# Kernel optimization log

Hardware: AMD Instinct MI355X
Metric: run time of the kernel (lower is better)

The kernel has to match this reference:

```python
import jax
import jax.numpy as jnp
from jax import lax
import numpy as np

D_MODEL = 2048
BATCH = 4
SEQ = 2048
DEPTH = 4
DEC_BATCH = 8
DEC_SEQ = 4
PAST_LEN = 16384

W_A = D_MODEL // 4
CONV_K = 31
HD_B = 128
W_B = D_MODEL // 4
HB = W_B // HD_B
DIL_CONFIGS = ((128, 1), (512, 4), (2048, 16))
N_DIL = len(DIL_CONFIGS)
Q_BLOCK = 128
W_C = D_MODEL // 2
HC = 4
DV_C = W_C // HC
DK_C = DV_C // 2
RET_CHUNK = 128
D_MIX = W_A + W_B + W_C
D_IN = 2 * W_A + 3 * N_DIL * W_B + 2 * HC * DK_C + 2 * W_C
D_FF = 4 * D_MODEL
ROPE_THETA = 10000.0
ALPHA = (2 * DEPTH) ** 0.25
BETA = (8 * DEPTH) ** -0.25
LN_EPS = 1e-5
NEG_INF = -1e30


def layer_norm(x, g=None, b=None):
    x32 = x.astype(jnp.float32)
    mu = x32.mean(-1, keepdims=True)
    var = jnp.square(x32 - mu).mean(-1, keepdims=True)
    y = (x32 - mu) * lax.rsqrt(var + LN_EPS)
    if g is not None:
        y = y * g.astype(jnp.float32) + b.astype(jnp.float32)
    return y.astype(x.dtype)


def rope(x, pos):
    half = x.shape[-1] // 2
    inv = ROPE_THETA ** (-jnp.arange(half, dtype=jnp.float32) / half)
    ang = pos.astype(jnp.float32)[:, None] * inv[None, :]
    cos = jnp.cos(ang)[:, None, :]
    sin = jnp.sin(ang)[:, None, :]
    x32 = x.astype(jnp.float32)
    x1, x2 = x32[..., :half], x32[..., half:]
    return jnp.concatenate([x1 * cos - x2 * sin, x2 * cos + x1 * sin], axis=-1).astype(x.dtype)


def split_proj(z):
    sizes = (W_A, W_A, N_DIL * W_B, N_DIL * W_B, N_DIL * W_B, HC * DK_C, HC * DK_C, W_C, W_C)
    return jnp.split(z, np.cumsum(sizes)[:-1].tolist(), axis=-1)


def project_heads(z, pos):
    a, ga, qb, kb, vb, qc, kc, vc, gc = split_proj(z)
    B_, T = z.shape[0], z.shape[1]
    u = a * jax.nn.sigmoid(ga)
    qb = rope(qb.reshape(B_, T, N_DIL * HB, HD_B), pos).reshape(B_, T, N_DIL, HB, HD_B)
    kb = rope(kb.reshape(B_, T, N_DIL * HB, HD_B), pos).reshape(B_, T, N_DIL, HB, HD_B)
    vb = vb.reshape(B_, T, N_DIL, HB, HD_B)
    qc = rope(qc.reshape(B_, T, HC, DK_C), pos).astype(jnp.float32)
    kc = rope(kc.reshape(B_, T, HC, DK_C), pos).astype(jnp.float32) * (DK_C ** -0.5)
    vc = vc.reshape(B_, T, HC, DV_C).astype(jnp.float32)
    return u, qb, kb, vb, qc, kc, vc, gc


def causal_dwconv(u_ext, w, b):
    y = lax.conv_general_dilated(u_ext, w[:, None, :].astype(u_ext.dtype), (1,), 'VALID',
                                 dimension_numbers=('NWC', 'WIO', 'NWC'),
                                 feature_group_count=u_ext.shape[-1])
    return y + b


def conv_tail(y, g, b):
    return jax.nn.silu(layer_norm(y, g, b))


def dilated_prompt(q, k, v, window, dil):
    B_, T, H, hd = q.shape
    nw = window // dil
    S = T // dil
    nblk = -(-S // Q_BLOCK)
    nprev = -(-nw // Q_BLOCK)
    pad_r = nblk * Q_BLOCK - S

    def streams(x):
        return x.reshape(B_, S, dil, H, hd).transpose(0, 2, 1, 3, 4)

    qs = jnp.pad(streams(q), ((0, 0), (0, 0), (0, pad_r), (0, 0), (0, 0)))
    qs = qs.reshape(B_, dil, nblk, Q_BLOCK, H, hd)

    def key_blocks(x):
        xp = jnp.pad(streams(x), ((0, 0), (0, 0), (nprev * Q_BLOCK, pad_r), (0, 0), (0, 0)))
        xp = xp.reshape(B_, dil, nblk + nprev, Q_BLOCK, H, hd)
        return jnp.concatenate([xp[:, :, j:j + nblk] for j in range(nprev + 1)], axis=3)

    kbk, vbk = key_blocks(k), key_blocks(v)
    qi = jnp.arange(Q_BLOCK)
    ki = jnp.arange((nprev + 1) * Q_BLOCK)
    blk = jnp.arange(nblk)
    k_idx = blk[:, None, None] * Q_BLOCK + ki[None, None, :] - nprev * Q_BLOCK
    dist = (qi[None, :, None] + nprev * Q_BLOCK) - ki[None, None, :]
    mask = (dist >= 0) & (dist <= nw) & (k_idx >= 0)
    s = jnp.einsum('bgnqhd,bgnkhd->bgnhqk', qs, kbk).astype(jnp.float32) * (hd ** -0.5)
    s = jnp.where(mask[None, None, :, None], s, NEG_INF)
    m = s.max(-1, keepdims=True)
    p = jnp.exp(s - m)
    den = p.sum(-1, keepdims=True)
    o = jnp.einsum('bgnhqk,bgnkhd->bgnqhd', p / den, vbk.astype(jnp.float32))
    lse = (m + jnp.log(den))[..., 0]
    o = o.reshape(B_, dil, nblk * Q_BLOCK, H, hd)[:, :, :S].transpose(0, 2, 1, 3, 4).reshape(B_, T, H, hd)
    lse = lse.transpose(0, 1, 2, 4, 3).reshape(B_, dil, nblk * Q_BLOCK, H)[:, :, :S]
    lse = lse.transpose(0, 2, 1, 3).reshape(B_, T, H)
    return o.astype(q.dtype), lse


def dilated_sample(q, k_all, v_all, window, dil):
    Tn, hd = q.shape[1], q.shape[-1]
    L = k_all.shape[1] - Tn
    nw = window // dil
    idx = L + jnp.arange(Tn)[:, None] - dil * jnp.arange(nw + 1)[None, :]
    valid = idx >= 0
    idx = jnp.maximum(idx, 0)
    kg = k_all[:, idx]
    vg = v_all[:, idx]
    s = jnp.einsum('bqhd,bqjhd->bhqj', q, kg).astype(jnp.float32) * (hd ** -0.5)
    s = jnp.where(valid[None, None], s, NEG_INF)
    m = s.max(-1, keepdims=True)
    p = jnp.exp(s - m)
    den = p.sum(-1, keepdims=True)
    o = jnp.einsum('bhqj,bqjhd->bqhd', p / den, vg.astype(jnp.float32))
    lse = (m + jnp.log(den))[..., 0].transpose(0, 2, 1)
    return o.astype(q.dtype), lse


def merge_dilations(outs, lses):
    wts = jax.nn.softmax(jnp.stack(lses, 0), axis=0)
    o = jnp.einsum('gbth,gbthd->bthd', wts, jnp.stack(outs, 0).astype(jnp.float32))
    return o.reshape(o.shape[0], o.shape[1], W_B).astype(outs[0].dtype)


def retention_log_decay():
    return jnp.log1p(-jnp.exp2(-5.0 - jnp.arange(HC, dtype=jnp.float32)))


def retention_chunk(S, q, k, v, log_gamma):
    C = q.shape[1]
    n = jnp.arange(C, dtype=jnp.float32)
    diff = n[:, None] - n[None, :]
    decay = jnp.where(diff >= 0, jnp.exp(log_gamma[:, None, None] * jnp.maximum(diff, 0.0)), 0.0)
    inner = jnp.exp(log_gamma[None, :] * (n[:, None] + 1.0))
    kdec = jnp.exp(log_gamma[None, :] * (C - 1.0 - n[:, None]))
    cdec = jnp.exp(log_gamma * C)
    sc = jnp.einsum('bnhd,bmhd->bhnm', q, k) * decay[None]
    o = jnp.einsum('bhnm,bmhe->bnhe', sc, v) + jnp.einsum('bnhd,bhde->bnhe', q, S) * inner[None, :, :, None]
    S_new = S * cdec[None, :, None, None] + jnp.einsum('bmhd,bmhe->bhde', k * kdec[None, :, :, None], v)
    return S_new, o


def retention_prompt(q, k, v, log_gamma):
    B_, T = q.shape[0], q.shape[1]
    nc = T // RET_CHUNK

    def to_chunks(x):
        return x.reshape(B_, nc, RET_CHUNK, x.shape[2], x.shape[3]).swapaxes(0, 1)

    S0 = jnp.zeros((B_, HC, DK_C, DV_C), jnp.float32)
    S, o = lax.scan(lambda St, inp: retention_chunk(St, inp[0], inp[1], inp[2], log_gamma),
                    S0, (to_chunks(q), to_chunks(k), to_chunks(v)))
    o = o.swapaxes(0, 1).reshape(B_, T, HC, DV_C)
    return o, S


def retention_out(o, gate):
    B_, T = o.shape[0], o.shape[1]
    gn = layer_norm(o).reshape(B_, T, W_C)
    return jax.nn.silu(gate) * gn.astype(gate.dtype)


def mix_prompt(z, pos, conv_w_l, conv_b_l, conv_g_l, conv_beta_l, log_gamma):
    u, qb, kb, vb, qc, kc, vc, gc = project_heads(z, pos)
    T = z.shape[1]
    u_ext = jnp.pad(u, ((0, 0), (CONV_K - 1, 0), (0, 0)))
    ya = conv_tail(causal_dwconv(u_ext, conv_w_l, conv_b_l), conv_g_l, conv_beta_l)
    outs, lses, wins = [], [], []
    for g, (window, dil) in enumerate(DIL_CONFIGS):
        o, lse = dilated_prompt(qb[:, :, g], kb[:, :, g], vb[:, :, g], window, dil)
        outs.append(o)
        lses.append(lse)
        L = min(window, T)
        wins.append(jnp.stack([kb[:, T - L:, g], vb[:, T - L:, g]], axis=2))
    yb = merge_dilations(outs, lses)
    oc, S = retention_prompt(qc, kc, vc, log_gamma)
    yc = retention_out(oc, gc)
    y = jnp.concatenate([ya, yb, yc], axis=-1)
    return y, (u_ext[:, T:], wins, S)


def mix_sample(z, pos, conv_buf, win_bufs, S, conv_w_l, conv_b_l, conv_g_l, conv_beta_l, log_gamma):
    u, qb, kb, vb, qc, kc, vc, gc = project_heads(z, pos)
    Tn = z.shape[1]
    u_ext = jnp.concatenate([conv_buf.astype(u.dtype), u], axis=1)
    ya = conv_tail(causal_dwconv(u_ext, conv_w_l, conv_b_l), conv_g_l, conv_beta_l)
    outs, lses, wins = [], [], []
    for g, (window, dil) in enumerate(DIL_CONFIGS):
        buf = win_bufs[g].astype(kb.dtype)
        k_all = jnp.concatenate([buf[:, :, 0], kb[:, :, g]], axis=1)
        v_all = jnp.concatenate([buf[:, :, 1], vb[:, :, g]], axis=1)
        o, lse = dilated_sample(qb[:, :, g], k_all, v_all, window, dil)
        outs.append(o)
        lses.append(lse)
        wins.append(jnp.stack([k_all[:, Tn:], v_all[:, Tn:]], axis=2))
    yb = merge_dilations(outs, lses)
    S_new, oc = retention_chunk(S.astype(jnp.float32), qc, kc, vc, log_gamma)
    yc = retention_out(oc, gc)
    y = jnp.concatenate([ya, yb, yc], axis=-1)
    return y, (u_ext[:, Tn:], wins, S_new)


def decoder_layer(x, c, mix_fn, w_ada_l, b_ada_l, w_in_l, w_o_l, ln1_g_l, ln1_b_l,
                  w_up_l, w_down_l, ln2_g_l, ln2_b_l):
    mod = jax.nn.silu(c) @ w_ada_l + b_ada_l
    sh1, sc1, g1, sh2, sc2, g2 = jnp.split(mod, 6, axis=-1)
    h = x * (1.0 + sc1[:, None]) + sh1[:, None]
    y, states = mix_fn(h @ w_in_l)
    x = layer_norm(ALPHA * x + g1[:, None] * (y @ w_o_l), ln1_g_l, ln1_b_l)
    h = x * (1.0 + sc2[:, None]) + sh2[:, None]
    f = jnp.square(jax.nn.relu(h @ w_up_l)) @ w_down_l
    x = layer_norm(ALPHA * x + g2[:, None] * f, ln2_g_l, ln2_b_l)
    return x, states


def setup_inputs(seed: int = 0) -> dict:
    key = jax.random.key(seed)
    ks = jax.random.split(key, 24)

    def nrm(k, shape, scale=1.0):
        return jax.random.normal(k, shape, jnp.float32) * scale

    win_len = [min(w, PAST_LEN) for w, _ in DIL_CONFIGS]
    return {
        'x_prompt': nrm(ks[0], (BATCH, SEQ, D_MODEL)),
        'x_sample': nrm(ks[1], (DEC_BATCH, DEC_SEQ, D_MODEL)),
        'cache_conv': nrm(ks[2], (DEPTH, DEC_BATCH, CONV_K - 1, W_A), 0.5),
        'cache_win1': nrm(ks[3], (DEPTH, DEC_BATCH, win_len[0], 2, HB, HD_B)),
        'cache_win2': nrm(ks[4], (DEPTH, DEC_BATCH, win_len[1], 2, HB, HD_B)),
        'cache_win3': nrm(ks[5], (DEPTH, DEC_BATCH, win_len[2], 2, HB, HD_B)),
        'state_ret': nrm(ks[6], (DEPTH, DEC_BATCH, HC, DK_C, DV_C), 0.5),
        'c_prompt': nrm(ks[7], (BATCH, D_MODEL)),
        'c_sample': nrm(ks[8], (DEC_BATCH, D_MODEL)),
        'w_ada': nrm(ks[9], (DEPTH, D_MODEL, 6 * D_MODEL), 0.5 * D_MODEL ** -0.5),
        'b_ada': nrm(ks[10], (DEPTH, 6 * D_MODEL), 0.02),
        'w_in': nrm(ks[11], (DEPTH, D_MODEL, D_IN), D_MODEL ** -0.5),
        'conv_w': nrm(ks[12], (DEPTH, CONV_K, W_A), CONV_K ** -0.5),
        'conv_b': nrm(ks[13], (DEPTH, W_A), 0.02),
        'conv_ln_g': 1.0 + nrm(ks[14], (DEPTH, W_A), 0.02),
        'conv_ln_b': nrm(ks[15], (DEPTH, W_A), 0.02),
# ... rest of the reference not shown
```

## Files before the change

kernel.hip:

```cpp
#include <hip/hip_runtime.h>
#include <cstdio>
#include <cstdint>

#ifndef PROBE_DUP
#define PROBE_DUP 0x0u
#endif
#define DUP(k) ((int)((PROBE_DUP >> (k)) & 1u))
#ifndef MK_ONE_LAUNCH
#define MK_ONE_LAUNCH 1
#endif

constexpr int DM = 2048, NB = 4, SEQ = 2048, DEPTH = 4, NBS = 8, TS = 4, PAST = 16384;
constexpr int WA = 512, CONVK = 31, HDB = 128, WB = 512, NHB = 4, NDIL = 3;
constexpr int WC = 1024, NHC = 4, DVC = 256, DKC = 128, RCH = 128, NCH = SEQ / RCH;
constexpr int DIN = 8704, DFF = 8192;
constexpr int MP = NB * SEQ;
constexpr int MS = NBS * TS;
constexpr int MT = MP + MS;
constexpr int OFF_A = 0, OFF_GA = 512, OFF_QB = 1024, OFF_KB = 2560, OFF_VB = 4096, OFF_QC = 5632, OFF_KC = 6144, OFF_VC = 6656, OFF_GC = 7680;
constexpr float LN_EPS = 1e-5f;
constexpr float ALPHA = 1.681792830507429f;
constexpr float SQ_ATT = 0.12751743082459868f;
constexpr float KS_RET = 0.08838834764831845f;
constexpr float LOG2E = 1.4426950408889634f;
// ... 14 lines not shown
constexpr size_t WS_WSCI = 3 * MiB + 640 * 1024;
constexpr int NIN16 = 5632, NIN8 = 3072;
constexpr size_t WS_WO = 144 * MiB;
constexpr size_t WS_WUP = 176 * MiB;
constexpr size_t WS_WDN = 304 * MiB;
constexpr size_t WS_X = 432 * MiB;
constexpr size_t WS_H = 498 * MiB;
constexpr size_t WS_Z = 532 * MiB;
constexpr size_t WS_Y = 668 * MiB;
constexpr size_t WS_F = 702 * MiB;
constexpr size_t WS_ATTO = 830 * MiB;
constexpr size_t WS_ATTL = 854 * MiB;
constexpr size_t WS_KV = 855 * MiB;
constexpr size_t WS_ZS = 887 * MiB;
constexpr size_t WS_TS = 889 * MiB;
constexpr size_t WS_FS = 890 * MiB;
constexpr size_t WS_X2 = 891 * MiB;
constexpr size_t WS_H2 = 957 * MiB;
constexpr size_t WS_H8 = 991 * MiB;
constexpr size_t WS_WSC = 3 * MiB + 512 * 1024;
constexpr size_t WS_HSC = 3 * MiB + 768 * 1024;
constexpr size_t WS_END = 1008 * MiB;
constexpr int CW_BAR = 4096;

constexpr int SCR_BYTES = 143360;
constexpr int MISC_OFF = SCR_BYTES;
constexpr int LDS_BYTES = 147456;
constexpr int NWAVES = 8, NTHR = 512;
__host__ __device__ __forceinline__ int map16(int j) { return j < 4 ? j : j < 16 ? j + 6 : j + 8; }
__host__ __device__ __forceinline__ int map8(int j) { return j < 6 ? j + 4 : j < 8 ? j + 16 : j + 22; }
__host__ __device__ __forceinline__ int pos16(int c) { return map16(c >> 8) * 256 + (c & 255); }
__host__ __device__ __forceinline__ int pos8(int c) { return map8(c >> 8) * 256 + (c & 255); }
namespace pg8 {
#define PG8_LAS __attribute__((address_space(3)))
typedef unsigned short bf16_t;
typedef short bf16x8 __attribute__((ext_vector_type(8)));
typedef float f32x4 __attribute__((ext_vector_type(4)));
typedef unsigned u32x4 __attribute__((ext_vector_type(4)));
typedef int i32x4_t __attribute__((ext_vector_type(4)));
constexpr int BM = 256, BK = 64, HALF = 128, HTB = HALF * BK * 2  , STAGE_BYTES = 8 * HTB, NXCD = 8, WGM = 8;

__host__ __device__ __forceinline__ int lds_byte(int r, int c) { const int st = (r >> 4) * 2 + (c >> 5), rr = r & 15, cc = c & 31, ob = rr * 64 + cc * 2; return st * 1024 + (ob ^ (((ob >> 9) & 1) << 5)); }
__host__ __device__ __forceinline__ void stage_rc(int b, int& R, int& C) { const int st = b / 1024, sb = b % 1024, swz = sb ^ (((sb >> 9) & 1) << 5); R = (st >> 1) * 16 + swz / 64; C = (st & 1) * 32 + (swz % 64) / 2; }
__host__ __device__ __forceinline__ int perm32(int rho) { const int n = rho >> 4, i = rho & 15; return 8 * (i >> 2) + 4 * n + (i & 3); }

struct Unit { int pm, pn; };
// ... 21 lines not shown
    __host__ __device__ bool next(int i, Unit& u) const {
        long L;
        if (split) { if (c < nshort0) { if (i >= light) return false; L = (long)c * light + i; } else { if (i >= heavy) return false; L = (long)nshort0 * light + (long)(c - nshort0) * heavy + i; } }
        else L = (long)i * G + c;
        if (L >= nwg) return false;
        return base.next((int)L, u);
    }
    __device__ __forceinline__ void a_ready(const Unit&) const {}
    __device__ __forceinline__ void done(const Unit&) const {}
};

__device__ __forceinline__ unsigned cvt_pk_bf16(float lo, float hi) { unsigned r; asm volatile("v_cvt_pk_bf16_f32 %0, %1, %2" : "=v"(r) : "v"(lo), "v"(hi)); return r; }
typedef unsigned u32x2 __attribute__((ext_vector_type(2)));
template <bool I8> struct EpiZ {
    static constexpr bool PERM = true, AFTER_DRAIN = false;
    bf16_t* Z; const float* rope; float* out; int layer; const float* hs; const float* wsc;
    __device__ __forceinline__ void operator()(const f32x4 (&acc)[2][2][4][2], const Unit& u, int wr, int wc, int fr, int fq) const {
        const int pn = I8 ? map8(u.pn) : map16(u.pn), b = u.pm >> 3, rbase = u.pm * BM + wr * 64 + fr, cl = wc * 32 + 8 * fq;
        f32x4 cs[2][2];
        if (I8) {
#pragma unroll
            for (int bj = 0; bj < 2; ++bj)
#pragma unroll
                for (int n = 0; n < 2; ++n) cs[bj][n] = *(const f32x4*)(wsc + u.pn * BM + bj * HALF + cl + 4 * n);
        }
        const int type = pn < 4 ? 0 : pn < 10 ? 1 : pn < 16 ? 2 : pn < 22 ? 3 : pn < 24 ? 4 : pn < 26 ? 5 : 6;
#pragma unroll
        for (int ai = 0; ai < 2; ++ai)
#pragma unroll
            for (int m = 0; m < 4; ++m) {
                const int r = rbase + ai * HALF + m * 16, t = r & 2047;
                bf16_t* zrow = Z + (size_t)r * DIN;
                float rs = 1.0f; if (I8) rs = hs[r];
#pragma unroll
                for (int bj = 0; bj < 2; ++bj) {
                    f32x4 v0 = acc[ai][bj][m][0], v1 = acc[ai][bj][m][1];
                    if (I8) { const i32x4_t a0 = __builtin_bit_cast(i32x4_t, v0), a1 = __builtin_bit_cast(i32x4_t, v1);
#pragma unroll
                        for (int i = 0; i < 4; ++i) { v0[i] = (float)a0[i] * (rs * cs[bj][0][i]); v1[i] = (float)a1[i] * (rs * cs[bj][1][i]); } }
                    const int cpos = pn * BM + bj * HALF;
                    if (type == 0) {
                        const int ch = ((cpos + cl) >> 3) * 4;
                        f32x4 uu;
#pragma unroll
                        for (int i = 0; i < 4; ++i) uu[i] = v0[i] / (1.0f + __expf(-v1[i]));
                        u32x2 w; w.x = cvt_pk_bf16(uu[0], uu[1]); w.y = cvt_pk_bf16(uu[2], uu[3]);
                        *(u32x2*)(zrow + ch) = w;
// ... 41 lines not shown
#pragma unroll
            for (int n = 0; n < 2; ++n) gv[bj][n] = *(const f32x4*)(gate + (size_t)b * 12288 + col0 + bj * HALF + n * 16) * wscale;
#pragma unroll
        for (int ai = 0; ai < 2; ++ai)
#pragma unroll
            for (int m = 0; m < 4; ++m) { const size_t off = (size_t)(row0 + ai * HALF + m * 16) * DM + col0;
#pragma unroll
                for (int bj = 0; bj < 2; ++bj)
#pragma unroll
                    for (int n = 0; n < 2; ++n) { const f32x4 xs = *(const f32x4*)(xsrc + off + bj * HALF + n * 16);
                        *(f32x4*)(X + off + bj * HALF + n * 16) = xs * ALPHA + gv[bj][n] * acc[ai][bj][m][n]; } }
    }
};
__device__ __forceinline__ unsigned e4m3x2(float a, float b) { return (unsigned)__builtin_amdgcn_cvt_pk_fp8_f32(fminf(a, 448.f), fminf(b, 448.f), 0, false) & 0xffffu; }
struct EpiUp {
    static constexpr bool PERM = true, AFTER_DRAIN = false;
    unsigned char* O; const float* hs; const float* wsc;
    __device__ __forceinline__ void operator()(const f32x4 (&acc)[2][2][4][2], const Unit& u, int wr, int wc, int fr, int fq) const {
        const int row0 = u.pm * BM + wr * 64 + fr, col0 = u.pn * BM + wc * 32 + 8 * fq;
        f32x4 cs[2][2];
#pragma unroll
        for (int bj = 0; bj < 2; ++bj)
#pragma unroll
            for (int n = 0; n < 2; ++n) cs[bj][n] = *(const f32x4*)(wsc + col0 + bj * HALF + 4 * n);
#pragma unroll
        for (int ai = 0; ai < 2; ++ai)
#pragma unroll
            for (int m = 0; m < 4; ++m) { const int r = row0 + ai * HALF + m * 16; unsigned char* rowp = O + (size_t)r * DFF + col0; const float rs = hs[r];
#pragma unroll
                for (int bj = 0; bj < 2; ++bj) { const i32x4_t a0 = __builtin_bit_cast(i32x4_t, acc[ai][bj][m][0]), a1 = __builtin_bit_cast(i32x4_t, acc[ai][bj][m][1]); f32x4 v0, v1;
#pragma unroll
                    for (int i = 0; i < 4; ++i) { const float a = fmaxf((float)a0[i] * (rs * cs[bj][0][i]), 0.f), c = fmaxf((float)a1[i] * (rs * cs[bj][1][i]), 0.f); v0[i] = a * a; v1[i] = c * c; }
                    u32x2 w; w.x = e4m3x2(v0[0], v0[1]) | (e4m3x2(v0[2], v0[3]) << 16); w.y = e4m3x2(v1[0], v1[1]) | (e4m3x2(v1[2], v1[3]) << 16);
                    *(u32x2*)(rowp + bj * HALF) = w; } }
    }
};
template <class Epi, class Sched, bool ALIGN_EPI = false, bool SP2 = false, int OPK = 0>
__device__ __forceinline__ void gemm_phase(PG8_LAS unsigned char* lds, const Gemm g, const Sched& S, const Epi& E) {
    constexpr bool FP8 = (OPK == 1), I8 = (OPK == 2);
    int tid_op = (int)threadIdx.x; asm volatile("" : "+v"(tid_op));
    const int tid = tid_op, wid = __builtin_amdgcn_readfirstlane(tid >> 6), lane = tid & 63, wr = wid >> 2, wc = wid & 3, fr = lane & 15, fq = lane >> 4;
    const int K = g.K, nt = K / BK;
    unsigned voffA[2], voffB[2];
#pragma unroll
    for (int i = 0; i < 2; ++i) { int R, C; stage_rc(tid * 16 + i * 8192, R, C); const int Rb = Epi::PERM ? ((R & ~31) + perm32(R & 31)) : R;
        voffA[i] = (unsigned)(R * K + C) * 2u; voffB[i] = (unsigned)(Rb * K + C) * 2u; }
    const size_t kstep = (size_t)(BK * 2);
// ... 228 lines not shown
            __builtin_amdgcn_fence(__ATOMIC_RELEASE, "agent");
            asm volatile("s_waitcnt vmcnt(0)" ::: "memory");
            const unsigned og = xb_add(&bar[XB_TOP], 1u);
            const unsigned tg = og / nx;
            if (og + 1u == (tg + 1u) * nx) xb_add(&bar[XB_TOPGEN], 1u);
            else XB_SPIN(xb_ld(&bar[XB_TOPGEN]) == tg, bar);
            __builtin_amdgcn_fence(__ATOMIC_ACQUIRE, "agent");
            xb_add(&bar[XB_XGEN(b.x)], 1u);
            asm volatile("s_waitcnt vmcnt(0)" ::: "memory");
        } else {
            XB_SPIN(xb_ld(&bar[XB_XGEN(b.x)]) == gen, bar);
            __builtin_amdgcn_fence(__ATOMIC_ACQUIRE, "agent");
            asm volatile("s_waitcnt vmcnt(0)" ::: "memory");
        }
    }
    __syncthreads();
}
struct Ctx { LAS unsigned char* lds; int wave, bid, G; };
#define TID tid_
#define LANE lane_
__device__ __forceinline__ int opaque_tid() { int t = (int)threadIdx.x; asm volatile("" : "+v"(t)); return t; }
#define DECL_TID const int tid_ = opaque_tid(); const int lane_ = tid_ & 63; (void)lane_;

__device__ __forceinline__ void phase_mod(const Ctx& C, const float* cP, const float* cS, const float* w_ada, const float* b_ada, float* mod, float* rope, const float* w_up, float* wsc, const float* w_in, float* wsci) {
    DECL_TID
    {
        LAS float* redm = (LAS float*)(C.lds + 98304);
        for (int u = C.bid; u < DEPTH * 64; u += C.G) {
            const int l = u >> 6, n0 = (u & 63) * 128;
            const float* wp = w_up + ((size_t)l * DM + C.wave * 256) * DFF + n0 + 2 * LANE;
            float m0 = 0.f, m1 = 0.f;
#pragma unroll 16
            for (int k = 0; k < 256; ++k) { const f32x2 w = *(const f32x2*)(wp + (size_t)k * DFF); m0 = fmaxf(m0, fabsf(w[0])); m1 = fmaxf(m1, fabsf(w[1])); }
            redm[C.wave * 128 + 2 * LANE] = m0; redm[C.wave * 128 + 2 * LANE + 1] = m1;
            __syncthreads();
            if (TID < 128) { float m = 0.f;
#pragma unroll
                for (int w = 0; w < 8; ++w) m = fmaxf(m, redm[w * 128 + TID]);
                wsc[l * DFF + n0 + TID] = m * (1.0f / 127.0f); }
            __syncthreads();
        }
        for (int u = C.bid; u < DEPTH * (NIN8 / 128); u += C.G) {
            const int l = u / (NIN8 / 128), n0 = (u % (NIN8 / 128)) * 128;
            const float* wp = w_in + ((size_t)l * DM + C.wave * 256) * DIN + perm_in(pos8(n0 + 2 * LANE));
            float m0 = 0.f, m1 = 0.f;
#pragma unroll 16
            for (int k = 0; k < 256; ++k) { const f32x2 w = *(const f32x2*)(wp + (size_t)k * DIN); m0 = fmaxf(m0, fabsf(w[0])); m1 = fmaxf(m1, fabsf(w[1])); }
            redm[C.wave * 128 + 2 * LANE] = m0; redm[C.wave * 128 + 2 * LANE + 1] = m1;
            __syncthreads();
            if (TID < 128) { float m = 0.f;
#pragma unroll
                for (int w = 0; w < 8; ++w) m = fmaxf(m, redm[w * 128 + TID]);
                wsci[l * NIN8 + n0 + TID] = m * (1.0f / 127.0f); }
            __syncthreads();
        }
    }
    for (int i = C.bid * NTHR + TID; i < 2052 * 64; i += C.G * NTHR) {
        const int p = i >> 6, f = i & 63;
        const double inv = exp2(-(double)f * (13.287712379549449 / 64.0));
        const double ang = (double)(p < 2048 ? p : PAST + p - 2048) * inv;
        double s, c; sincos(ang, &s, &c);
        rope[2 * i] = (float)c; rope[2 * i + 1] = (float)s;
    }
    LAS float* scs = (LAS float*)C.lds;
    LAS float* red = (LAS float*)(C.lds + 98304);
    for (int i = TID; i < 12 * 2048; i += NTHR) { const int r = i >> 11, k = i & 2047; const float v = r < 4 ? cP[r * 2048 + k] : cS[(r - 4) * 2048 + k]; scs[i] = silu_f(v); }
    __syncthreads();
    for (int u = C.bid; u < DEPTH * 192; u += C.G) {
        const int l = u / 192, n0 = (u % 192) * 64;
        const float* wp = w_ada + ((size_t)l * 2048 + C.wave * 256) * 12288 + n0 + LANE;
        float acc[12];
#pragma unroll
        for (int r = 0; r < 12; ++r) acc[r] = 0.f;
#pragma unroll 4
        for (int k = 0; k < 256; k += 4) {
            const float w0 = wp[(size_t)k * 12288], w1 = wp[(size_t)(k + 1) * 12288], w2 = wp[(size_t)(k + 2) * 12288], w3 = wp[(size_t)(k + 3) * 12288];
#pragma unroll
            for (int r = 0; r < 12; ++r) { const f32x4 s = *(const LAS f32x4*)(scs + r * 2048 + C.wave * 256 + k); acc[r] += (s[0] * w0 + s[1] * w1) + (s[2] * w2 + s[3] * w3); }
        }
#pragma unroll
        for (int r = 0; r < 12; ++r) red[(C.wave * 12 + r) * 64 + LANE] = acc[r];
        __syncthreads();
        for (int i = TID; i < 768; i += NTHR) { const int r = i >> 6, c = i & 63; float s = 0.f;
#pragma unroll
            for (int w = 0; w < 8; ++w) s += red[(w * 12 + r) * 64 + c];
            mod[((size_t)l * 12 + r) * 12288 + n0 + c] = s + b_ada[l * 12288 + n0 + c]; }
        __syncthreads();
    }
}

__device__ __forceinline__ void transpose_item(const float* W, int K, int N, int ldw, bf16* WT, bool perm, LAS float* scr, int item, int lane) {
    const int nblk = N / 32, kb = item / nblk, nb = item % nblk, k0 = 64 * kb, n0 = 32 * nb;
    const int srcc = perm ? perm_in(pos16(n0 + (lane & 31))) : n0 + (lane & 31);
    { float t[32];
#pragma unroll
      for (int i = 0; i < 32; ++i) t[i] = W[(size_t)(k0 + 2 * i + (lane >> 5)) * ldw + srcc];
#pragma unroll
      for (int i = 0; i < 32; ++i) scr[(2 * i + (lane >> 5)) * 33 + (lane & 31)] = t[i]; }
    LDS_WAIT(); asm volatile("" ::: "memory");
    const int c = lane & 7;
#pragma unroll
    for (int j = 0; j < 4; ++j) { const int n = (lane >> 3) + 8 * j; const LAS float* s = scr + (8 * c) * 33 + n;
        v4u o; o.x = pk2(s[0 * 33], s[1 * 33]); o.y = pk2(s[2 * 33], s[3 * 33]); o.z = pk2(s[4 * 33], s[5 * 33]); o.w = pk2(s[6 * 33], s[7 * 33]);
        *(v4u*)(WT + (size_t)(n0 + n) * K + k0 + 8 * c) = o; }
    LDS_WAIT(); asm volatile("" ::: "memory");
}
__device__ __forceinline__ void transpose_item_fp8(const float* W, int K, int N, unsigned char* WT8, float scale, LAS float* scr, int item, int lane) {
    const int nblk = N / 32, kb = item / nblk, nb = item % nblk, k0 = 128 * kb, n0 = 32 * nb;
#pragma unroll
    for (int hh = 0; hh < 2; ++hh) { float t[32];
// ... 4 lines not shown
    LDS_WAIT(); asm volatile("" ::: "memory");
    const int n = lane & 31, kc = lane >> 5; const LAS float* s = scr + (64 * kc) * 33 + n;
    unsigned char* dst = WT8 + (size_t)(n0 + n) * K + k0 + 64 * kc;
#pragma unroll
    for (int j = 0; j < 4; ++j) { v4u o;
        o.x = fp8x2(s[(16 * j + 0) * 33] * scale, s[(16 * j + 1) * 33] * scale) | (fp8x2(s[(16 * j + 2) * 33] * scale, s[(16 * j + 3) * 33] * scale) << 16);
        o.y = fp8x2(s[(16 * j + 4) * 33] * scale, s[(16 * j + 5) * 33] * scale) | (fp8x2(s[(16 * j + 6) * 33] * scale, s[(16 * j + 7) * 33] * scale) << 16);
        o.z = fp8x2(s[(16 * j + 8) * 33] * scale, s[(16 * j + 9) * 33] * scale) | (fp8x2(s[(16 * j + 10) * 33] * scale, s[(16 * j + 11) * 33] * scale) << 16);
        o.w = fp8x2(s[(16 * j + 12) * 33] * scale, s[(16 * j + 13) * 33] * scale) | (fp8x2(s[(16 * j + 14) * 33] * scale, s[(16 * j + 15) * 33] * scale) << 16);
        *(v4u*)(dst + 16 * j) = o; }
    LDS_WAIT(); asm volatile("" ::: "memory");
}
__device__ __forceinline__ void transpose_item_i8(const float* W, int K, int N, int ldw, bool perm, unsigned char* WT8, const float* wsc, LAS float* scr, int item, int lane) {
    const int nblk = N / 32, kb = item / nblk, nb = item % nblk, k0 = 128 * kb, n0 = 32 * nb;
    const int srcc = perm ? perm_in(pos8(n0 + (lane & 31))) : n0 + (lane & 31);
#pragma unroll
    for (int hh = 0; hh < 2; ++hh) { float t[32];
#pragma unroll
      for (int i = 0; i < 32; ++i) t[i] = W[(size_t)(k0 + 64 * hh + 2 * i + (lane >> 5)) * ldw + srcc];
#pragma unroll
      for (int i = 0; i < 32; ++i) scr[(64 * hh + 2 * i + (lane >> 5)) * 33 + (lane & 31)] = t[i]; }
    LDS_WAIT(); asm volatile("" ::: "memory");
    const int n = lane & 31, kc = lane >> 5; const LAS float* s = scr + (64 * kc) * 33 + n;
    const float sc = wsc[n0 + n], inv = sc > 0.f ? 1.0f / sc : 0.f;
    unsigned char* dst = WT8 + (size_t)(n0 + n) * K + k0 + 64 * kc;
#pragma unroll
    for (int j = 0; j < 4; ++j) { v4u o;
        o.x = q8x4(s[(16 * j + 0) * 33], s[(16 * j + 1) * 33], s[(16 * j + 2) * 33], s[(16 * j + 3) * 33], inv);
        o.y = q8x4(s[(16 * j + 4) * 33], s[(16 * j + 5) * 33], s[(16 * j + 6) * 33], s[(16 * j + 7) * 33], inv);
        o.z = q8x4(s[(16 * j + 8) * 33], s[(16 * j + 9) * 33], s[(16 * j + 10) * 33], s[(16 * j + 11) * 33], inv);
        o.w = q8x4(s[(16 * j + 12) * 33], s[(16 * j + 13) * 33], s[(16 * j + 14) * 33], s[(16 * j + 15) * 33], inv);
        *(v4u*)(dst + 16 * j) = o; }
    LDS_WAIT(); asm volatile("" ::: "memory");
}
__device__ __forceinline__ void modulate_row_bf16(const float* xrow, const float* sc, const float* sh, bf16* hrow, int lane) {
#pragma unroll
    for (int j = 0; j < 8; ++j) { const int c = 4 * lane + 256 * j; const f32x4 x = *(const f32x4*)(xrow + c), a = *(const f32x4*)(sc + c), d = *(const f32x4*)(sh + c);
        const f32x4 h = x * (a + 1.0f) + d; v2u w; w.x = pk2(h[0], h[1]); w.y = pk2(h[2], h[3]); *(v2u*)(hrow + c) = w; }
}
__device__ __forceinline__ void phase_prep(const Ctx& C, const float* const* in, float* out, unsigned char* ws) {
    DECL_TID
    LAS float* scr = (LAS float*)(C.lds + C.wave * 17408);
    const int gw = C.bid * NWAVES + C.wave, NGW = C.G * NWAVES;
    constexpr int I_IN = (DM / 64) * (NIN16 / 32), I_IN8 = (DM / 128) * (NIN8 / 32), I_O = (DM / 64) * (DM / 32), I_UP = (DM / 128) * (DFF / 32), I_DN = (DFF / 128) * (DM / 32), I_L = I_IN + I_IN8 + I_O + I_UP + I_DN;
    constexpr int N_CONV = DEPTH * I_L, N_WROW = DEPTH * NBS * (124 + 508 + 2044), N_CROW = DEPTH * NBS * 26, N_ALL = N_CONV + N_WROW + N_CROW + MT;
    const float* mod = (const float*)(ws + WS_MOD);
    for (int it = gw; it < N_ALL; it += NGW) {
        int r = it;
        if (r < N_CONV) {
            const int l = r / I_L; r -= l * I_L;
            if (r < I_IN) { transpose_item(in[11] + (size_t)l * DM * DIN, DM, NIN16, DIN, (bf16*)(ws + WS_WIN) + (size_t)l * NIN16 * DM, true, scr, r, LANE); continue; } r -= I_IN;
            if (r < I_IN8) { transpose_item_i8(in[11] + (size_t)l * DM * DIN, DM, NIN8, DIN, true, ws + WS_WIN8 + (size_t)l * NIN8 * DM, (const float*)(ws + WS_WSCI) + l * NIN8, scr, r, LANE); continue; } r -= I_IN8;
            if (r < I_O) { transpose_item(in[16] + (size_t)l * DM * DM, DM, DM, DM, (bf16*)(ws + WS_WO) + (size_t)l * DM * DM, false, scr, r, LANE); continue; } r -= I_O;
            if (r < I_UP) { transpose_item_i8(in[19] + (size_t)l * DM * DFF, DM, DFF, DFF, false, ws + WS_WUP + (size_t)l * DFF * DM, (const float*)(ws + WS_WSC) + l * DFF, scr, r, LANE); continue; } r -= I_UP;
            transpose_item_fp8(in[20] + (size_t)l * DFF * DM, DFF, DM, ws + WS_WDN + (size_t)l * DM * DFF, WDN_SCALE, scr, r, LANE); continue;
        }
        r -= N_CONV;
        if (r < N_WROW) {
            const int lb = r / 2676, j = r % 2676; int g, row; if (j < 124) { g = 0; row = j; } else if (j < 632) { g = 1; row = j - 124; } else { g = 2; row = j - 632; }
            const int L = 128 << (2 * g);
            const float* src = (g == 0 ? in[3] : g == 1 ? in[4] : in[5]) + ((size_t)lb * L + row + 4) * 1024;
            float* dst = out + (g == 0 ? O_W1S : g == 1 ? O_W2S : O_W3S) + ((size_t)lb * L + row) * 1024;
#pragma unroll
            for (int j4 = 0; j4 < 4; ++j4) *(f32x4*)(dst + 4 * LANE + 256 * j4) = *(const f32x4*)(src + 4 * LANE + 256 * j4);
            continue;
        }
        r -= N_WROW;
        if (r < N_CROW) {
            const int lb = r / 26, row = r % 26;
            const float* src = in[2] + ((size_t)lb * 30 + row + 4) * WA; float* dst = out + O_CS + ((size_t)lb * 30 + row) * WA;
#pragma unroll
            for (int j4 = 0; j4 < 2; ++j4) *(f32x4*)(dst + 4 * LANE + 256 * j4) = *(const f32x4*)(src + 4 * LANE + 256 * j4);
            continue;
        }
        r -= N_CROW;
        {
            const float* xrow = r < MP ? in[0] + (size_t)r * DM : in[1] + (size_t)(r - MP) * DM;
// ... 131 lines not shown
}

template <int MODE>
__device__ __forceinline__ void mini_gemm_i8(const Ctx& C, const unsigned char* A, int lda, const float* hs, const unsigned char* Bt, const float* wsc, int N, int K, void* outp, int ldo) {
    DECL_TID
    const int fr = LANE & 15, fq = LANE >> 4, kw = K / 8;
    LAS int* red = (LAS int*)C.lds;
    for (int u = C.bid; u < N / 16; u += C.G) {
        v4i_t acc0 = (v4i_t){0, 0, 0, 0}, acc1 = acc0;
        const unsigned char* bp = Bt + (size_t)(16 * u + fr) * K + C.wave * kw + 16 * fq;
        const unsigned char* ap0 = A + (size_t)fr * lda + C.wave * kw + 16 * fq; const unsigned char* ap1 = ap0 + (size_t)16 * lda;
#pragma unroll
        for (int k = 0; k < kw; k += 64) {
            const v4i_t b = *(const v4i_t*)(bp + k), a0 = *(const v4i_t*)(ap0 + k), a1 = *(const v4i_t*)(ap1 + k);
            acc0 = MFMAI8(a0, b, acc0); acc1 = MFMAI8(a1, b, acc1);
        }
        *(LAS v4i_t*)(red + ((C.wave * 2 + 0) * 64 + LANE) * 4) = acc0;
        *(LAS v4i_t*)(red + ((C.wave * 2 + 1) * 64 + LANE) * 4) = acc1;
        __syncthreads();
        { const int rt = TID >> 8, ln = (TID >> 2) & 63, i = TID & 3; int s = 0;
#pragma unroll
          for (int w = 0; w < 8; ++w) s += red[((w * 2 + rt) * 64 + ln) * 4 + i];
          const int row = 16 * rt + 4 * (ln >> 4) + i, col = 16 * u + (ln & 15);
          const float val = (float)s * (hs[row] * wsc[col]);
          if (MODE == 0) { const float rl = fmaxf(val, 0.f); ((unsigned char*)outp)[(size_t)row * ldo + col] = (unsigned char)(fp8x2(rl * rl, 0.f) & 0xffu); }
          else ((float*)outp)[(size_t)row * ldo + perm_in(pos8(col))] = val; }
        __syncthreads();
    }
}

__device__ __forceinline__ void attn_unit(const Ctx& C, int uidx, const bf16* Z, bf16* ATTO, float* ATTL) {
    DECL_TID
    const int i16 = uidx & 15, rest = uidx >> 4, g = rest % 3, bh = rest / 3, h = bh & 3, b = bh >> 2;
    const int dil = 1 << (2 * g), r = i16 & (dil - 1), qblk = i16 >> (2 * g);
    const int fr = LANE & 15, fq = LANE >> 4, wave = C.wave;
    constexpr int PK = 272;
    LAS unsigned char* Kimg = C.lds; LAS unsigned char* Vimg = C.lds + 128 * PK;
    const size_t rs = (size_t)dil * DIN;
    const bf16* zb = Z + ((size_t)b * SEQ + r) * DIN;
    const int qc = OFF_QB + g * 512 + h * 128, kc = OFF_KB + g * 512 + h * 128, vc = OFF_VB + g * 512 + h * 128;
    const int m0 = qblk * 128, qi = 16 * wave + fr;
    bf16x8 qf[4];
    { const bf16* qp = zb + (size_t)(m0 + qi) * rs + qc + 8 * fq;
#pragma unroll
      for (int s = 0; s < 4; ++s) qf[s] = *(const bf16x8*)(qp + 32 * s); }
    float mrun = -1e30f, lrun = 0.f; f32x4 o[8];
#pragma unroll
// ... 354 lines not shown
constexpr int NPH = 2 + 8 * DEPTH;
struct Args { const float* in[23]; float* out; unsigned char* ws; int ph_lo, ph_hi; };
static_assert(sizeof(Args) == 23 * 8 + 8 + 8 + 8, "Args has no padding");

__global__ void __launch_bounds__(NTHR, 2) fwd(Args args) {
    extern __shared__ __attribute__((aligned(16))) unsigned char lds_raw[];
    Ctx C;
    C.lds = (LAS unsigned char*)lds_raw;
    C.wave = __builtin_amdgcn_readfirstlane((int)(threadIdx.x >> 6)); C.bid = blockIdx.x; C.G = gridDim.x;
    volatile LAS unsigned* MISC = (volatile LAS unsigned*)(C.lds + MISC_OFF);
    for (int u = (int)threadIdx.x; u < (LDS_BYTES - MISC_OFF) / 4; u += NTHR) MISC[u] = 0u;
    __syncthreads();
    unsigned char* ws = args.ws; float* out = args.out; const float* const* in = args.in;
    XcdBarrier bar = xcd_barrier_post((unsigned*)(ws + WS_CTL) + CW_BAR, MISC + 8);
    const int lo = args.ph_lo, hi = args.ph_hi;
#define IN(k) (lo <= (k) && (k) < hi)
#define SEAM(k) do { if (IN(k) && IN((k) + 1)) xcd_barrier(bar); } while (0)

    float* mod = (float*)(ws + WS_MOD); float* rope = (float*)(ws + WS_ROPE);
    bf16* H = (bf16*)(ws + WS_H); bf16* Z = (bf16*)(ws + WS_Z); bf16* Y = (bf16*)(ws + WS_Y); unsigned char* F = ws + WS_F;
    float* X = (float*)(ws + WS_X); bf16* ATTO = (bf16*)(ws + WS_ATTO); float* ATTL = (float*)(ws + WS_ATTL); bf16* SPREV = (bf16*)(ws + WS_KV);
    float* ZS = (float*)(ws + WS_ZS); float* TSr = (float*)(ws + WS_TS); unsigned char* FS = ws + WS_FS;

    if (PM(0) && IN(0)) { for (int rep = 0; rep < 1 + DUP(0); ++rep) phase_mod(C, in[7], in[8], in[9], in[10], mod, rope, in[19], (float*)(ws + WS_WSC), in[11], (float*)(ws + WS_WSCI)); }
    SEAM(0);
    if (PM(1) && IN(1)) { for (int rep = 0; rep < 1 + DUP(1); ++rep) phase_prep(C, in, out, ws); }
    SEAM(1);

    for (int l = 0; l < DEPTH; ++l) {
        const int pb = 2 + 8 * l;
        const bf16* Wi = (const bf16*)(ws + WS_WIN) + (size_t)l * NIN16 * DM; const unsigned char* Wi8 = ws + WS_WIN8 + (size_t)l * NIN8 * DM; const float* wsci = (const float*)(ws + WS_WSCI) + l * NIN8; const bf16* Wo = (const bf16*)(ws + WS_WO) + (size_t)l * DM * DM;
        const unsigned char* Wu = ws + WS_WUP + (size_t)l * DFF * DM; const float* wsc = (const float*)(ws + WS_WSC) + l * DFF; const unsigned char* Wd = ws + WS_WDN + (size_t)l * DM * DFF;
        if (PM(2) && IN(pb + 0)) for (int rep = 0; rep < 1 + DUP(2); ++rep) {
            const unsigned char* H8 = ws + WS_H8; const float* hsc = (const float*)(ws + WS_HSC);
            mini_gemm<0>(C, H + (size_t)MP * DM, DM, Wi, NIN16, DM, ZS, DIN);
            mini_gemm_i8<1>(C, H8 + (size_t)MP * DM, DM, hsc + MP, Wi8, wsci, NIN8, DM, ZS, DIN);
            {
                pg8::Gemm g{H, Wi, MP, NIN16, DM}; pg8::StaticOrder S; S.init(MP, NIN16, C.G, C.bid);
                pg8::EpiZ<false> E{Z, rope, out, l, hsc, wsci};
                pg8::gemm_phase<pg8::EpiZ<false>, pg8::StaticOrder, true, true>(C.lds, g, S, E);
            }
            {
                pg8::Gemm g{(const bf16*)H8, (const bf16*)Wi8, MP, NIN8, DM / 2}; pg8::SplitOrder S; S.init(MP, NIN8, C.G, C.bid, (MP / 256) * (NIN16 / 256));
                pg8::EpiZ<true> E{Z, rope, out, l, hsc, wsci};
                pg8::gemm_phase<pg8::EpiZ<true>, pg8::SplitOrder, true, true, 2>(C.lds, g, S, E);
            }
        }
        SEAM(pb + 0);
        if (PM(3) && IN(pb + 1)) for (int rep = 0; rep < 1 + DUP(3); ++rep) {
            for (int u = C.bid; u < 1320; u += C.G) {
                if (u < 768) { if (PM(10)) attn_unit(C, u, Z, ATTO, ATTL); }
                else if (u < 896) { if (PM(11)) ret_scan_unit(C, u - 768, l, Z, SPREV, out); }
                else if (u < 1152) { if (PM(12)) conv_unit(C, u - 896, l, Z, Y, in); }
                else if (u < 1160) { if (PM(13)) conv_s_unit(C, u - 1152, l, ZS, Y, in, out); }
                else if (u < 1288) { if (PM(14)) attn_s_unit(C, u - 1160, l, ZS, rope, Y, in, out); }
// ... 65 lines not shown
```

Before: 4.206 ms.

## Split weight amax reduction across K with atomicMax and widen adaLN tiles

Per-column absmax for the int8 up and input-projection weights is now reduced over K-slices in many more blocks, merged with atomicMax on float bits stored in a control area, and the 1/127 scale is applied at each point of use. The separate amax loops are merged into one work list with the adaLN matvec, which now gives each block 192 columns and three accumulator sets per row. The aim is to spread the prologue phase over more blocks and cut its serial per-block work. The atomicMax trick needs the control area to start at zero and relies on non-negative floats ordering like unsigned integers.

```diff
diff --git a/kernel.hip b/kernel.hip
--- a/kernel.hip
+++ b/kernel.hip
@@ -60,6 +60,8 @@
 constexpr size_t WS_HSC = 3 * MiB + 768 * 1024;
 constexpr size_t WS_END = 1008 * MiB;
 constexpr int CW_BAR = 4096;
+constexpr int CW_AMAX_UP = 16384, CW_AMAX_IN = 49152;
+constexpr float QS = 1.0f / 127.0f;
 
 constexpr int SCR_BYTES = 143360;
 constexpr int MISC_OFF = SCR_BYTES;
@@ -127,7 +129,7 @@
 #pragma unroll
             for (int bj = 0; bj < 2; ++bj)
 #pragma unroll
-                for (int n = 0; n < 2; ++n) cs[bj][n] = *(const f32x4*)(wsc + u.pn * BM + bj * HALF + cl + 4 * n);
+                for (int n = 0; n < 2; ++n) cs[bj][n] = *(const f32x4*)(wsc + u.pn * BM + bj * HALF + cl + 4 * n) * QS;
         }
         const int type = pn < 4 ? 0 : pn < 10 ? 1 : pn < 16 ? 2 : pn < 22 ? 3 : pn < 24 ? 4 : pn < 26 ? 5 : 6;
 #pragma unroll
@@ -215,7 +217,7 @@
 #pragma unroll
         for (int bj = 0; bj < 2; ++bj)
 #pragma unroll
-            for (int n = 0; n < 2; ++n) cs[bj][n] = *(const f32x4*)(wsc + col0 + bj * HALF + 4 * n);
+            for (int n = 0; n < 2; ++n) cs[bj][n] = *(const f32x4*)(wsc + col0 + bj * HALF + 4 * n) * QS;
 #pragma unroll
         for (int ai = 0; ai < 2; ++ai)
 #pragma unroll
@@ -490,39 +492,8 @@
 __device__ __forceinline__ int opaque_tid() { int t = (int)threadIdx.x; asm volatile("" : "+v"(t)); return t; }
 #define DECL_TID const int tid_ = opaque_tid(); const int lane_ = tid_ & 63; (void)lane_;
 
-__device__ __forceinline__ void phase_mod(const Ctx& C, const float* cP, const float* cS, const float* w_ada, const float* b_ada, float* mod, float* rope, const float* w_up, float* wsc, const float* w_in, float* wsci) {
+__device__ __forceinline__ void phase_mod(const Ctx& C, const float* cP, const float* cS, const float* w_ada, const float* b_ada, float* mod, float* rope, const float* w_up, unsigned* amax_up, const float* w_in, unsigned* amax_in) {
     DECL_TID
-    {
-        LAS float* redm = (LAS float*)(C.lds + 98304);
-        for (int u = C.bid; u < DEPTH * 64; u += C.G) {
-            const int l = u >> 6, n0 = (u & 63) * 128;
-            const float* wp = w_up + ((size_t)l * DM + C.wave * 256) * DFF + n0 + 2 * LANE;
-            float m0 = 0.f, m1 = 0.f;
-#pragma unroll 16
-            for (int k = 0; k < 256; ++k) { const f32x2 w = *(const f32x2*)(wp + (size_t)k * DFF); m0 = fmaxf(m0, fabsf(w[0])); m1 = fmaxf(m1, fabsf(w[1])); }
-            redm[C.wave * 128 + 2 * LANE] = m0; redm[C.wave * 128 + 2 * LANE + 1] = m1;
-            __syncthreads();
-            if (TID < 128) { float m = 0.f;
-#pragma unroll
-                for (int w = 0; w < 8; ++w) m = fmaxf(m, redm[w * 128 + TID]);
-                wsc[l * DFF + n0 + TID] = m * (1.0f / 127.0f); }
-            __syncthreads();
-        }
-        for (int u = C.bid; u < DEPTH * (NIN8 / 128); u += C.G) {
-            const int l = u / (NIN8 / 128), n0 = (u % (NIN8 / 128)) * 128;
-            const float* wp = w_in + ((size_t)l * DM + C.wave * 256) * DIN + perm_in(pos8(n0 + 2 * LANE));
-            float m0 = 0.f, m1 = 0.f;
-#pragma unroll 16
-            for (int k = 0; k < 256; ++k) { const f32x2 w = *(const f32x2*)(wp + (size_t)k * DIN); m0 = fmaxf(m0, fabsf(w[0])); m1 = fmaxf(m1, fabsf(w[1])); }
-            redm[C.wave * 128 + 2 * LANE] = m0; redm[C.wave * 128 + 2 * LANE + 1] = m1;
-            __syncthreads();
-            if (TID < 128) { float m = 0.f;
-#pragma unroll
-                for (int w = 0; w < 8; ++w) m = fmaxf(m, redm[w * 128 + TID]);
-                wsci[l * NIN8 + n0 + TID] = m * (1.0f / 127.0f); }
-            __syncthreads();
-        }
-    }
     for (int i = C.bid * NTHR + TID; i < 2052 * 64; i += C.G * NTHR) {
         const int p = i >> 6, f = i & 63;
         const double inv = exp2(-(double)f * (13.287712379549449 / 64.0));
@@ -534,26 +505,51 @@
     LAS float* red = (LAS float*)(C.lds + 98304);
     for (int i = TID; i < 12 * 2048; i += NTHR) { const int r = i >> 11, k = i & 2047; const float v = r < 4 ? cP[r * 2048 + k] : cS[(r - 4) * 2048 + k]; scs[i] = silu_f(v); }
     __syncthreads();
-    for (int u = C.bid; u < DEPTH * 192; u += C.G) {
-        const int l = u / 192, n0 = (u % 192) * 64;
-        const float* wp = w_ada + ((size_t)l * 2048 + C.wave * 256) * 12288 + n0 + LANE;
-        float acc[12];
-#pragma unroll
-        for (int r = 0; r < 12; ++r) acc[r] = 0.f;
-#pragma unroll 4
-        for (int k = 0; k < 256; k += 4) {
-            const float w0 = wp[(size_t)k * 12288], w1 = wp[(size_t)(k + 1) * 12288], w2 = wp[(size_t)(k + 2) * 12288], w3 = wp[(size_t)(k + 3) * 12288];
-#pragma unroll
-            for (int r = 0; r < 12; ++r) { const f32x4 s = *(const LAS f32x4*)(scs + r * 2048 + C.wave * 256 + k); acc[r] += (s[0] * w0 + s[1] * w1) + (s[2] * w2 + s[3] * w3); }
-        }
-#pragma unroll
-        for (int r = 0; r < 12; ++r) red[(C.wave * 12 + r) * 64 + LANE] = acc[r];
-        __syncthreads();
-        for (int i = TID; i < 768; i += NTHR) { const int r = i >> 6, c = i & 63; float s = 0.f;
-#pragma unroll
-            for (int w = 0; w < 8; ++w) s += red[(w * 12 + r) * 64 + c];
-            mod[((size_t)l * 12 + r) * 12288 + n0 + c] = s + b_ada[l * 12288 + n0 + c]; }
-        __syncthreads();
+    for (int u = C.bid; u < 704; u += C.G) {
+        if (u < 256) {
+            const int l = u >> 6, n0 = (u & 63) * 192;
+            const float* wp = w_ada + ((size_t)l * 2048 + C.wave * 256) * 12288 + n0;
+            float a0[12], a1[12], a2[12];
+#pragma unroll
+            for (int r = 0; r < 12; ++r) { a0[r] = 0.f; a1[r] = 0.f; a2[r] = 0.f; }
+#pragma unroll 2
+            for (int k = 0; k < 256; k += 4) {
+                f32x2 wa[4]; float wb[4];
+#pragma unroll
+                for (int j = 0; j < 4; ++j) { wa[j] = *(const f32x2*)(wp + (size_t)(k + j) * 12288 + 2 * LANE); wb[j] = wp[(size_t)(k + j) * 12288 + 128 + LANE]; }
+#pragma unroll
+                for (int r = 0; r < 12; ++r) { const f32x4 s = *(const LAS f32x4*)(scs + r * 2048 + C.wave * 256 + k);
+                    a0[r] += (s[0] * wa[0][0] + s[1] * wa[1][0]) + (s[2] * wa[2][0] + s[3] * wa[3][0]);
+                    a1[r] += (s[0] * wa[0][1] + s[1] * wa[1][1]) + (s[2] * wa[2][1] + s[3] * wa[3][1]);
+                    a2[r] += (s[0] * wb[0] + s[1] * wb[1]) + (s[2] * wb[2] + s[3] * wb[3]); }
+            }
+#pragma unroll
+            for (int hf = 0; hf < 2; ++hf) {
+#pragma unroll
+                for (int r = 0; r < 6; ++r) { LAS float* rr = red + (C.wave * 6 + r) * 192; rr[2 * LANE] = a0[6 * hf + r]; rr[2 * LANE + 1] = a1[6 * hf + r]; rr[128 + LANE] = a2[6 * hf + r]; }
+                __syncthreads();
+                for (int i = TID; i < 6 * 192; i += NTHR) { const int r = i / 192, c = i % 192; float s = 0.f;
+#pragma unroll
+                    for (int w = 0; w < 8; ++w) s += red[(w * 6 + r) * 192 + c];
+                    mod[((size_t)l * 12 + 6 * hf + r) * 12288 + n0 + c] = s + b_ada[l * 12288 + n0 + c]; }
+                __syncthreads();
+            }
+        } else {
+            const bool up = u < 512; const int v = up ? u - 256 : u - 512;
+            int l, n0, krows; const float* wp; size_t ldw; unsigned* dst;
+            if (up) { l = v >> 6; n0 = ((v >> 1) & 31) * 256; krows = 128; ldw = DFF; wp = w_up + ((size_t)l * DM + (v & 1) * 1024 + C.wave * 128) * DFF + n0 + 4 * LANE; dst = amax_up + l * DFF + n0; }
+            else { l = v / 48; const int t = v % 48; n0 = (t >> 2) * 256; krows = 64; ldw = DIN; wp = w_in + ((size_t)l * DM + (t & 3) * 512 + C.wave * 64) * DIN + perm_in(pos8(n0 + 4 * LANE)); dst = amax_in + l * NIN8 + n0; }
+            f32x4 m = (f32x4){0.f, 0.f, 0.f, 0.f};
+#pragma unroll 8
+            for (int k = 0; k < krows; ++k) { const f32x4 w = *(const f32x4*)(wp + (size_t)k * ldw); m[0] = fmaxf(m[0], fabsf(w[0])); m[1] = fmaxf(m[1], fabsf(w[1])); m[2] = fmaxf(m[2], fabsf(w[2])); m[3] = fmaxf(m[3], fabsf(w[3])); }
+            *(LAS f32x4*)(red + C.wave * 256 + 4 * LANE) = m;
+            __syncthreads();
+            if (TID < 256) { float mm = 0.f;
+#pragma unroll
+                for (int w = 0; w < 8; ++w) mm = fmaxf(mm, red[w * 256 + TID]);
+                atomicMax(dst + TID, __builtin_bit_cast(unsigned, mm)); }
+            __syncthreads();
+        }
     }
 }
 
@@ -604,7 +600,7 @@
       for (int i = 0; i < 32; ++i) scr[(64 * hh + 2 * i + (lane >> 5)) * 33 + (lane & 31)] = t[i]; }
     LDS_WAIT(); asm volatile("" ::: "memory");
     const int n = lane & 31, kc = lane >> 5; const LAS float* s = scr + (64 * kc) * 33 + n;
-    const float sc = wsc[n0 + n], inv = sc > 0.f ? 1.0f / sc : 0.f;
+    const float sc = wsc[n0 + n] * QS, inv = sc > 0.f ? 1.0f / sc : 0.f;
     unsigned char* dst = WT8 + (size_t)(n0 + n) * K + k0 + 64 * kc;
 #pragma unroll
     for (int j = 0; j < 4; ++j) { v4u o;
@@ -632,9 +628,9 @@
         if (r < N_CONV) {
             const int l = r / I_L; r -= l * I_L;
             if (r < I_IN) { transpose_item(in[11] + (size_t)l * DM * DIN, DM, NIN16, DIN, (bf16*)(ws + WS_WIN) + (size_t)l * NIN16 * DM, true, scr, r, LANE); continue; } r -= I_IN;
-            if (r < I_IN8) { transpose_item_i8(in[11] + (size_t)l * DM * DIN, DM, NIN8, DIN, true, ws + WS_WIN8 + (size_t)l * NIN8 * DM, (const float*)(ws + WS_WSCI) + l * NIN8, scr, r, LANE); continue; } r -= I_IN8;
+            if (r < I_IN8) { transpose_item_i8(in[11] + (size_t)l * DM * DIN, DM, NIN8, DIN, true, ws + WS_WIN8 + (size_t)l * NIN8 * DM, (const float*)(ws + WS_CTL) + CW_AMAX_IN + l * NIN8, scr, r, LANE); continue; } r -= I_IN8;
             if (r < I_O) { transpose_item(in[16] + (size_t)l * DM * DM, DM, DM, DM, (bf16*)(ws + WS_WO) + (size_t)l * DM * DM, false, scr, r, LANE); continue; } r -= I_O;
-            if (r < I_UP) { transpose_item_i8(in[19] + (size_t)l * DM * DFF, DM, DFF, DFF, false, ws + WS_WUP + (size_t)l * DFF * DM, (const float*)(ws + WS_WSC) + l * DFF, scr, r, LANE); continue; } r -= I_UP;
+            if (r < I_UP) { transpose_item_i8(in[19] + (size_t)l * DM * DFF, DM, DFF, DFF, false, ws + WS_WUP + (size_t)l * DFF * DM, (const float*)(ws + WS_CTL) + CW_AMAX_UP + l * DFF, scr, r, LANE); continue; } r -= I_UP;
             transpose_item_fp8(in[20] + (size_t)l * DFF * DM, DFF, DM, ws + WS_WDN + (size_t)l * DM * DFF, WDN_SCALE, scr, r, LANE); continue;
         }
         r -= N_CONV;
@@ -812,7 +808,7 @@
 #pragma unroll
           for (int w = 0; w < 8; ++w) s += red[((w * 2 + rt) * 64 + ln) * 4 + i];
           const int row = 16 * rt + 4 * (ln >> 4) + i, col = 16 * u + (ln & 15);
-          const float val = (float)s * (hs[row] * wsc[col]);
+          const float val = (float)s * (hs[row] * (wsc[col] * QS));
           if (MODE == 0) { const float rl = fmaxf(val, 0.f); ((unsigned char*)outp)[(size_t)row * ldo + col] = (unsigned char)(fp8x2(rl * rl, 0.f) & 0xffu); }
           else ((float*)outp)[(size_t)row * ldo + perm_in(pos8(col))] = val; }
         __syncthreads();
@@ -1213,15 +1209,15 @@
     float* X = (float*)(ws + WS_X); bf16* ATTO = (bf16*)(ws + WS_ATTO); float* ATTL = (float*)(ws + WS_ATTL); bf16* SPREV = (bf16*)(ws + WS_KV);
     float* ZS = (float*)(ws + WS_ZS); float* TSr = (float*)(ws + WS_TS); unsigned char* FS = ws + WS_FS;
 
-    if (PM(0) && IN(0)) { for (int rep = 0; rep < 1 + DUP(0); ++rep) phase_mod(C, in[7], in[8], in[9], in[10], mod, rope, in[19], (float*)(ws + WS_WSC), in[11], (float*)(ws + WS_WSCI)); }
+    if (PM(0) && IN(0)) { for (int rep = 0; rep < 1 + DUP(0); ++rep) phase_mod(C, in[7], in[8], in[9], in[10], mod, rope, in[19], (unsigned*)(ws + WS_CTL) + CW_AMAX_UP, in[11], (unsigned*)(ws + WS_CTL) + CW_AMAX_IN); }
     SEAM(0);
     if (PM(1) && IN(1)) { for (int rep = 0; rep < 1 + DUP(1); ++rep) phase_prep(C, in, out, ws); }
     SEAM(1);
 
     for (int l = 0; l < DEPTH; ++l) {
         const int pb = 2 + 8 * l;
-        const bf16* Wi = (const bf16*)(ws + WS_WIN) + (size_t)l * NIN16 * DM; const unsigned char* Wi8 = ws + WS_WIN8 + (size_t)l * NIN8 * DM; const float* wsci = (const float*)(ws + WS_WSCI) + l * NIN8; const bf16* Wo = (const bf16*)(ws + WS_WO) + (size_t)l * DM * DM;
-        const unsigned char* Wu = ws + WS_WUP + (size_t)l * DFF * DM; const float* wsc = (const float*)(ws + WS_WSC) + l * DFF; const unsigned char* Wd = ws + WS_WDN + (size_t)l * DM * DFF;
+        const bf16* Wi = (const bf16*)(ws + WS_WIN) + (size_t)l * NIN16 * DM; const unsigned char* Wi8 = ws + WS_WIN8 + (size_t)l * NIN8 * DM; const float* wsci = (const float*)(ws + WS_CTL) + CW_AMAX_IN + l * NIN8; const bf16* Wo = (const bf16*)(ws + WS_WO) + (size_t)l * DM * DM;
+        const unsigned char* Wu = ws + WS_WUP + (size_t)l * DFF * DM; const float* wsc = (const float*)(ws + WS_CTL) + CW_AMAX_UP + l * DFF; const unsigned char* Wd = ws + WS_WDN + (size_t)l * DM * DFF;
         if (PM(2) && IN(pb + 0)) for (int rep = 0; rep < 1 + DUP(2); ++rep) {
             const unsigned char* H8 = ws + WS_H8; const float* hsc = (const float*)(ws + WS_HSC);
             mini_gemm<0>(C, H + (size_t)MP * DM, DM, Wi, NIN16, DM, ZS, DIN);
```

After: 4.146 ms. Within noise of the previous version (-1.4%).
